# Optimization experiments

Hardware: AMD Instinct MI355X
Metric: run time of the kernel (lower is better)

## Reference

```python
"""Hybrid YOCO-style decoder trunk: forgetting-attention (FoX) layers first, then
multi-head latent attention (MLA, DeepSeek-V3 style) layers that all read ONE shared
compressed K/V computed from the residual stream after the last FoX layer.
Every layer: pre-RMSNorm token mixer + residual, pre-RMSNorm squared-ReLU MLP + residual.
A final RMSNorm closes the trunk.

Inputs:  x (BATCH, SEQ, D_MODEL) float32 plus the learned parameters built in setup_inputs().
Output:  (BATCH, SEQ, D_MODEL).
"""
import jax, jax.numpy as jnp
from jax import lax

D_MODEL = 1024
BATCH = 2
SEQ = 8192
DEPTH = 2

N_A_LAYERS = DEPTH // 2
N_B_LAYERS = DEPTH - N_A_LAYERS
FOX_HEADS = 16
FOX_HEAD_DIM = D_MODEL // FOX_HEADS
FOX_WIDTH = FOX_HEADS * FOX_HEAD_DIM
FOX_IN_COLS = 3 * FOX_WIDTH + FOX_HEADS
MLA_HEADS = 8
QK_NOPE_DIM = 128
QK_ROPE_DIM = 64
V_HEAD_DIM = 128
Q_LORA_RANK = 384
KV_LORA_RANK = 256
ROPE_BASE = 10000.0
D_FF = 4 * D_MODEL
Q_BLOCK = 128
EPS = 1e-6


def rms_norm(x, g):
    xf = x.astype(jnp.float32)
    y = xf * lax.rsqrt(jnp.mean(xf * xf, axis=-1, keepdims=True) + EPS)
    return (y * g.astype(jnp.float32)).astype(x.dtype)


def sq_relu_mlp(h, w_up, w_down):
    return jnp.square(jax.nn.relu(h @ w_up)) @ w_down


def rope_tables(seq_len, dim):
    inv = 1.0 / (ROPE_BASE ** (jnp.arange(0, dim, 2, dtype=jnp.float32) / dim))
    ang = jnp.arange(seq_len, dtype=jnp.float32)[:, None] * inv[None, :]
    return jnp.cos(ang), jnp.sin(ang)


def apply_rope(t, cos, sin):
    cos = cos.astype(t.dtype)
    sin = sin.astype(t.dtype)
    half = t.shape[-1] // 2
    t1, t2 = t[..., :half], t[..., half:]
    return jnp.concatenate([t1 * cos - t2 * sin, t2 * cos + t1 * sin], axis=-1)


def causal_block_attention(logits_fn, q_parts, v):
    """Causal softmax attention swept over 128-query blocks.
    q_parts: tuple of (B, S, ...) query-side arrays; logits_fn(block_parts) -> (B, H, Q_BLOCK, S)
    float32 logits; v: (B, S, H, dv). Returns (B, S, H, dv)."""
    B, S = v.shape[0], v.shape[1]
    nb = S // Q_BLOCK
    blocks = tuple(jnp.moveaxis(t.reshape((B, nb, Q_BLOCK) + t.shape[2:]), 1, 0) for t in q_parts)
    kpos = jnp.arange(S)

    def one_block(args):
        i, qb = args
        logits = logits_fn(qb)
        qpos = i * Q_BLOCK + jnp.arange(Q_BLOCK)
        logits = jnp.where(kpos[None, :] <= qpos[:, None], logits, -jnp.inf)
        p = jax.nn.softmax(logits, axis=-1).astype(v.dtype)
        return jnp.einsum('bhqk,bkhd->bqhd', p, v)

    out = lax.map(one_block, (jnp.arange(nb), blocks))
    return jnp.moveaxis(out, 0, 1).reshape((B, S) + out.shape[3:])


def fox_mixer(h, w_in, b_f, w_out):
    B, S, _ = h.shape
    proj = h @ w_in
    q = proj[..., :FOX_WIDTH].reshape(B, S, FOX_HEADS, FOX_HEAD_DIM)
    k = proj[..., FOX_WIDTH:2 * FOX_WIDTH].reshape(B, S, FOX_HEADS, FOX_HEAD_DIM)
    v = proj[..., 2 * FOX_WIDTH:3 * FOX_WIDTH].reshape(B, S, FOX_HEADS, FOX_HEAD_DIM)
    f_logit = proj[..., 3 * FOX_WIDTH:].astype(jnp.float32) + b_f.astype(jnp.float32)
    cum = jnp.cumsum(jax.nn.log_sigmoid(f_logit), axis=1)
    c_keys = jnp.transpose(cum, (0, 2, 1))
    scale = FOX_HEAD_DIM ** -0.5

    def logits_fn(qb):
        q_blk, c_blk = qb
        s = jnp.einsum('bqhd,bkhd->bhqk', q_blk, k, preferred_element_type=jnp.float32) * scale
        return s + jnp.transpose(c_blk, (0, 2, 1))[..., None] - c_keys[:, :, None, :]

    ctx = causal_block_attention(logits_fn, (q, cum), v)
    return ctx.reshape(B, S, FOX_WIDTH) @ w_out


def mla_shared_kv(stream, kv_norm_g, w_kv_a, kv_a_norm_g, w_kv_b, cos, sin):
    B, S, _ = stream.shape
    src = rms_norm(stream, kv_norm_g)
    kv_a = src @ w_kv_a
    c_kv = rms_norm(kv_a[..., :KV_LORA_RANK], kv_a_norm_g)
    k_rope = apply_rope(kv_a[..., KV_LORA_RANK:], cos, sin)
    kv_b = (c_kv @ w_kv_b).reshape(B, S, MLA_HEADS, QK_NOPE_DIM + V_HEAD_DIM)
    k_nope = kv_b[..., :QK_NOPE_DIM]
    v = kv_b[..., QK_NOPE_DIM:]
    return k_nope, k_rope, v


def mla_mixer(h, w_q_a, q_a_norm_g, w_q_b, w_out, k_nope, k_rope, v, cos, sin):
    B, S, _ = h.shape
    c_q = rms_norm(h @ w_q_a, q_a_norm_g)
    q = (c_q @ w_q_b).reshape(B, S, MLA_HEADS, QK_NOPE_DIM + QK_ROPE_DIM)
    q_nope = q[..., :QK_NOPE_DIM]
    q_rope = apply_rope(q[..., QK_NOPE_DIM:], cos[:, None, :], sin[:, None, :])
    scale = (QK_NOPE_DIM + QK_ROPE_DIM) ** -0.5

    def logits_fn(qb):
        qn, qr = qb
        s = jnp.einsum('bqhd,bkhd->bhqk', qn, k_nope, preferred_element_type=jnp.float32)
        s = s + jnp.einsum('bqhr,bkr->bhqk', qr, k_rope, preferred_element_type=jnp.float32)
        return s * scale

    ctx = causal_block_attention(logits_fn, (q_nope, q_rope), v)
    return ctx.reshape(B, S, MLA_HEADS * V_HEAD_DIM) @ w_out


def setup_inputs(seed: int = 0) -> dict:
    key = jax.random.key(seed)
    ks = jax.random.split(key, 24)

    def w(k, shape, fan_in):
        return jax.random.normal(k, shape, jnp.float32) * (fan_in ** -0.5)

    def gain(k, shape):
        return 1.0 + 0.02 * jax.random.normal(k, shape, jnp.float32)

    return {
        "x": jax.random.normal(ks[0], (BATCH, SEQ, D_MODEL), jnp.float32),
        "norm_mix_g": gain(ks[1], (DEPTH, D_MODEL)),
        "norm_ffn_g": gain(ks[2], (DEPTH, D_MODEL)),
        "fox_w_in": w(ks[3], (N_A_LAYERS, D_MODEL, FOX_IN_COLS), D_MODEL),
        "fox_b_f": 1.0 + 0.1 * jax.random.normal(ks[4], (N_A_LAYERS, FOX_HEADS), jnp.float32),
        "fox_w_out": w(ks[5], (N_A_LAYERS, FOX_WIDTH, D_MODEL), FOX_WIDTH),
        "kv_norm_g": gain(ks[6], (D_MODEL,)),
        "mla_w_kv_a": w(ks[7], (D_MODEL, KV_LORA_RANK + QK_ROPE_DIM), D_MODEL),
        "mla_kv_a_norm_g": gain(ks[8], (KV_LORA_RANK,)),
        "mla_w_kv_b": w(ks[9], (KV_LORA_RANK, MLA_HEADS * (QK_NOPE_DIM + V_HEAD_DIM)), KV_LORA_RANK),
        "mla_w_q_a": w(ks[10], (N_B_LAYERS, D_MODEL, Q_LORA_RANK), D_MODEL),
        "mla_q_a_norm_g": gain(ks[11], (N_B_LAYERS, Q_LORA_RANK)),
        "mla_w_q_b": w(ks[12], (N_B_LAYERS, Q_LORA_RANK, MLA_HEADS * (QK_NOPE_DIM + QK_ROPE_DIM)), Q_LORA_RANK),
        "mla_w_out": w(ks[13], (N_B_LAYERS, MLA_HEADS * V_HEAD_DIM, D_MODEL), MLA_HEADS * V_HEAD_DIM),
        "ffn_w_up": w(ks[14], (DEPTH, D_MODEL, D_FF), D_MODEL),
        "ffn_w_down": w(ks[15], (DEPTH, D_FF, D_MODEL), D_FF),
        "final_norm_g": gain(ks[16], (D_MODEL,)),
    }


def reference(x, norm_mix_g, norm_ffn_g, fox_w_in, fox_b_f, fox_w_out, kv_norm_g,
              mla_w_kv_a, mla_kv_a_norm_g, mla_w_kv_b, mla_w_q_a, mla_q_a_norm_g,
              mla_w_q_b, mla_w_out, ffn_w_up, ffn_w_down, final_norm_g):
    S = x.shape[1]
    cos, sin = rope_tables(S, QK_ROPE_DIM)
    k_nope = k_rope = v_shared = None
    for layer in range(DEPTH):
        h = rms_norm(x, norm_mix_g[layer])
        if layer < N_A_LAYERS:
            x = x + fox_mixer(h, fox_w_in[layer], fox_b_f[layer], fox_w_out[layer])
        else:
            b = layer - N_A_LAYERS
            x = x + mla_mixer(h, mla_w_q_a[b], mla_q_a_norm_g[b], mla_w_q_b[b], mla_w_out[b],
                              k_nope, k_rope, v_shared, cos, sin)
        x = x + sq_relu_mlp(rms_norm(x, norm_ffn_g[layer]), ffn_w_up[layer], ffn_w_down[layer])
        if layer == N_A_LAYERS - 1:
            k_nope, k_rope, v_shared = mla_shared_kv(x, kv_norm_g, mla_w_kv_a, mla_kv_a_norm_g,
                                                     mla_w_kv_b, cos, sin)
    return rms_norm(x, final_norm_g)
```

## Files before the change

kernel.hip:

```cpp
#include <hip/hip_runtime.h>
#include <hip/hip_cooperative_groups.h>
#include <cstdio>
#include <cstdint>
namespace cg = cooperative_groups;
namespace pg8 {
#define PG8_LAS __attribute__((address_space(3)))
typedef unsigned short bf16_t;
typedef short bf16x8 __attribute__((ext_vector_type(8)));
typedef float f32x4 __attribute__((ext_vector_type(4)));
typedef unsigned u32x4 __attribute__((ext_vector_type(4)));
constexpr int BM = 256, BK = 64, HALF = 128, HTB = HALF * BK * 2  , STAGE_BYTES = 8 * HTB, NXCD = 8, WGM = 8;

__host__ __device__ __forceinline__ int lds_byte(int r, int c) { const int st = (r >> 4) * 2 + (c >> 5), rr = r & 15, cc = c & 31, ob = rr * 64 + cc * 2; return st * 1024 + (ob ^ (((ob >> 9) & 1) << 5)); }
__host__ __device__ __forceinline__ void stage_rc(int b, int& R, int& C) { const int st = b / 1024, sb = b % 1024, swz = sb ^ (((sb >> 9) & 1) << 5); R = (st >> 1) * 16 + swz / 64; C = (st & 1) * 32 + (swz % 64) / 2; }
__host__ __device__ __forceinline__ int perm32(int rho) { const int n = rho >> 4, i = rho & 15; return 8 * (i >> 2) + 4 * n + (i & 3); }

struct Unit { int pm, pn; };
struct Gemm { const bf16_t* A; const bf16_t* Bt; int M, N, K; };

struct StaticOrder {
    int nM, nN, nwg, G, c;
    __host__ __device__ void init(int M, int N, int G_, int c_) { nM = M / BM; nN = N / BM; nwg = nM * nN; G = G_; c = c_; }
    __host__ __device__ bool next(int i, Unit& u) const {
        const long L = (long)i * G + c; if (L >= nwg) return false;
        int wgid = (int)L; { const int q = nwg / NXCD, r = nwg % NXCD, xcd = wgid % NXCD, off = wgid / NXCD; wgid = (xcd < r ? xcd * (q + 1) : r * (q + 1) + (xcd - r) * q) + off; }
        const int nig = WGM * nN, gid = wgid / nig, fm = gid * WGM, gsz = (nM - fm) < WGM ? (nM - fm) : WGM;
        u.pm = fm + ((wgid % nig) % gsz); u.pn = (wgid % nig) / gsz; return true;
    }
    __device__ __forceinline__ void a_ready(const Unit&) const {}
    __device__ __forceinline__ void done(const Unit&) const {}
};

__device__ __forceinline__ unsigned cvt_pk_bf16(float lo, float hi) { unsigned r; asm volatile("v_cvt_pk_bf16_f32 %0, %1, %2" : "=v"(r) : "v"(lo), "v"(hi)); return r; }
typedef float f32x2 __attribute__((ext_vector_type(2)));
template <class Epi, class Sched, bool ALIGN_EPI = false, bool SP2 = false>
__device__ __forceinline__ void gemm_phase(PG8_LAS unsigned char* lds, const Gemm g, const Sched& S, const Epi& E) {
    int tid_ = threadIdx.x; asm volatile("" : "+v"(tid_));
    const int tid = tid_, wid = __builtin_amdgcn_readfirstlane(tid >> 6), lane = tid & 63, wr = wid >> 2, wc = wid & 3, fr = lane & 15, fq = lane >> 4;
    const int K = g.K, nt = K / BK;
    unsigned voffA[2], voffB[2];
#pragma unroll
    for (int i = 0; i < 2; ++i) { int R, C; stage_rc(tid * 16 + i * 8192, R, C); const int Rb = Epi::PERM ? ((R & ~31) + perm32(R & 31)) : R;
        voffA[i] = (unsigned)(R * K + C) * 2u; voffB[i] = (unsigned)(Rb * K + C) * 2u; }
    const size_t kstep = (size_t)(BK * 2);
    const size_t hstep = (size_t)HALF * K * 2;
    const size_t tstep = 2 * hstep;
    const unsigned ldsw = (unsigned)wid * 1024u;
    const int aoff = lds_byte(wr * 64 + fr, fq * 8), boff = lds_byte(wc * 32 + fr, fq * 8);
#define PG8_SA(b, h) (((b) * 2 + (h)) * HTB)
#define PG8_SB(b, h) ((4 + (b) * 2 + (h)) * HTB)
#define PG8_STAGE(bufoff, gbase, voff) do { _Pragma("unroll") for (int _i = 0; _i < 2; ++_i) \
        __builtin_amdgcn_global_load_lds((const unsigned*)((const char*)(gbase) + (voff)[_i]), (PG8_LAS unsigned*)(lds + (bufoff) + ldsw + _i * 8192), 16, 0, 0); } while (0)
#define PG8_LDA(dst, b, h) do { _Pragma("unroll") for (int m = 0; m < 4; ++m) _Pragma("unroll") for (int k = 0; k < 2; ++k) dst[m][k] = *(const PG8_LAS bf16x8*)(lds + PG8_SA(b, h) + aoff + m * 2048 + k * 1024); } while (0)
#define PG8_LDB(dst, b, h) do { _Pragma("unroll") for (int n = 0; n < 2; ++n) _Pragma("unroll") for (int k = 0; k < 2; ++k) dst[n][k] = *(const PG8_LAS bf16x8*)(lds + PG8_SB(b, h) + boff + n * 2048 + k * 1024); } while (0)
#define PG8_MMA(ai, bj, At, Bt) do { __builtin_amdgcn_s_setprio(1); _Pragma("unroll") for (int m = 0; m < 4; ++m) _Pragma("unroll") for (int n = 0; n < 2; ++n) _Pragma("unroll") for (int k = 0; k < 2; ++k) \
        acc[ai][bj][m][n] = __builtin_amdgcn_mfma_f32_16x16x32_bf16(Bt[n][k], At[m][k], acc[ai][bj][m][n], 0, 0, 0); __builtin_amdgcn_s_setprio(0); } while (0)
#define PG8_WAIT_V(n) asm volatile("s_waitcnt vmcnt(" #n ")" ::: "memory")
#define PG8_WAIT_L(n) asm volatile("s_waitcnt lgkmcnt(" #n ")" ::: "memory")
#define PG8_BAR __builtin_amdgcn_s_barrier()
#define PG8_SCHED __builtin_amdgcn_sched_barrier(0)
    Unit cur, nxt; int ui = 0;
    if (!S.next(0, cur)) return;
    f32x4 acc[2][2][4][2];
#pragma unroll
    for (int a = 0; a < 2; ++a)
#pragma unroll
        for (int b = 0; b < 2; ++b)
#pragma unroll
            for (int m = 0; m < 4; ++m)
#pragma unroll
                for (int n = 0; n < 2; ++n) acc[a][b][m][n] = (f32x4){0.f, 0.f, 0.f, 0.f};
    bf16x8 At[4][2], B0[2][2], B1[2][2];
    const char* cA = (const char*)g.A + (size_t)cur.pm * tstep; const char* cB = (const char*)g.Bt + (size_t)cur.pn * tstep;
    S.a_ready(cur);
    if constexpr (SP2) {
        PG8_STAGE(PG8_SB(0, 0), cB, voffB); PG8_STAGE(PG8_SB(0, 1), cB + hstep, voffB); PG8_STAGE(PG8_SA(0, 0), cA, voffA); PG8_STAGE(PG8_SA(0, 1), cA + hstep, voffA);
        if (wr == 1) PG8_BAR;
        PG8_WAIT_V(2); PG8_BAR;
        PG8_STAGE(PG8_SB(1, 0), cB + kstep, voffB); PG8_STAGE(PG8_SA(1, 0), cA + kstep, voffA); PG8_STAGE(PG8_SB(1, 1), cB + hstep + kstep, voffB);
        PG8_WAIT_V(6); PG8_BAR;
    } else {
        PG8_STAGE(PG8_SB(0, 0), cB, voffB); PG8_STAGE(PG8_SA(0, 0), cA, voffA); PG8_STAGE(PG8_SB(0, 1), cB + hstep, voffB); PG8_STAGE(PG8_SA(0, 1), cA + hstep, voffA);
        if (wr == 1) PG8_BAR;
        PG8_WAIT_V(4); PG8_BAR;
        PG8_STAGE(PG8_SB(1, 0), cB + kstep, voffB); PG8_STAGE(PG8_SA(1, 0), cA + kstep, voffA); PG8_STAGE(PG8_SB(1, 1), cB + hstep + kstep, voffB);
        PG8_WAIT_V(6); PG8_BAR;
    }
    for (;;) {
        const bool has_next = S.next(ui + 1, nxt);
        const char* nA = has_next ? (const char*)g.A + (size_t)nxt.pm * tstep : cA; const char* nB = has_next ? (const char*)g.Bt + (size_t)nxt.pn * tstep : cB;
#pragma unroll 1
        for (int t = 0; t < nt; t += 2) {
            const bool last = (t == nt - 2);
            const char* a1 = cA + (size_t)(t + 1) * kstep;
            const char* a2 = last ? nA : cA + (size_t)(t + 2) * kstep; const char* b2 = last ? nB : cB + (size_t)(t + 2) * kstep;
            const char* a3 = a2 + kstep; const char* b3 = b2 + kstep;
            if (last && has_next) S.a_ready(nxt);
            if constexpr (SP2) {
            PG8_LDB(B0, 0, 0); PG8_LDB(B1, 0, 1); PG8_SCHED; PG8_LDA(At, 0, 0); PG8_STAGE(PG8_SA(1, 1), a1 + hstep, voffA);
            PG8_WAIT_V(8); PG8_WAIT_L(0); PG8_BAR; PG8_MMA(0, 0, At, B0); PG8_MMA(0, 1, At, B1); PG8_BAR; PG8_SCHED;
            PG8_LDA(At, 0, 1); PG8_STAGE(PG8_SB(0, 0), b2, voffB); PG8_STAGE(PG8_SB(0, 1), b2 + hstep, voffB); PG8_STAGE(PG8_SA(0, 0), a2, voffA);
            PG8_WAIT_V(8); PG8_WAIT_L(0); PG8_BAR; PG8_MMA(1, 0, At, B0); PG8_MMA(1, 1, At, B1); PG8_BAR; PG8_SCHED;
            PG8_LDB(B0, 1, 0); PG8_LDB(B1, 1, 1); PG8_SCHED; PG8_LDA(At, 1, 0); PG8_STAGE(PG8_SA(0, 1), a2 + hstep, voffA);
            PG8_WAIT_V(8); PG8_WAIT_L(0); PG8_BAR; PG8_MMA(0, 0, At, B0); PG8_MMA(0, 1, At, B1); PG8_BAR; PG8_SCHED;
            PG8_LDA(At, 1, 1); PG8_STAGE(PG8_SB(1, 0), b3, voffB); PG8_STAGE(PG8_SB(1, 1), b3 + hstep, voffB); PG8_STAGE(PG8_SA(1, 0), a3, voffA);
            PG8_WAIT_V(8); PG8_WAIT_L(0); PG8_BAR; PG8_MMA(1, 0, At, B0); PG8_MMA(1, 1, At, B1); PG8_BAR; PG8_SCHED;
            } else {
            PG8_LDB(B0, 0, 0); PG8_SCHED; PG8_LDA(At, 0, 0); PG8_STAGE(PG8_SA(1, 1), a1 + hstep, voffA);
            PG8_WAIT_L(8); PG8_BAR; PG8_WAIT_L(0); PG8_MMA(0, 0, At, B0); PG8_BAR; PG8_SCHED;
            PG8_LDB(B1, 0, 1); PG8_STAGE(PG8_SB(0, 0), b2, voffB);
            PG8_BAR; PG8_WAIT_L(0); PG8_MMA(0, 1, At, B1); PG8_BAR;
            PG8_LDA(At, 0, 1); PG8_STAGE(PG8_SA(0, 0), a2, voffA);
            PG8_BAR; PG8_WAIT_L(0); PG8_MMA(1, 0, At, B0); PG8_BAR; PG8_SCHED;
            PG8_STAGE(PG8_SB(0, 1), b2 + hstep, voffB);
            PG8_WAIT_V(6); PG8_BAR; PG8_MMA(1, 1, At, B1); PG8_BAR;
            PG8_LDB(B0, 1, 0); PG8_SCHED; PG8_LDA(At, 1, 0); PG8_STAGE(PG8_SA(0, 1), a2 + hstep, voffA);
            PG8_WAIT_L(8); PG8_BAR; PG8_WAIT_L(0); PG8_MMA(0, 0, At, B0); PG8_BAR; PG8_SCHED;
            PG8_LDB(B1, 1, 1); PG8_STAGE(PG8_SB(1, 0), b3, voffB);
            PG8_BAR; PG8_WAIT_L(0); PG8_MMA(0, 1, At, B1); PG8_BAR;
            PG8_LDA(At, 1, 1); PG8_STAGE(PG8_SA(1, 0), a3, voffA);
            PG8_BAR; PG8_WAIT_L(0); PG8_MMA(1, 0, At, B0); PG8_BAR; PG8_SCHED;
            PG8_STAGE(PG8_SB(1, 1), b3 + hstep, voffB);
            PG8_WAIT_V(6); PG8_BAR; PG8_MMA(1, 1, At, B1); PG8_BAR;
            }
        }
        if constexpr (ALIGN_EPI) { if (wr == 0) PG8_BAR; }
        if constexpr (!Epi::AFTER_DRAIN) { E(acc, cur, wr, wc, fr, fq); S.done(cur); }
        if (!has_next) break;
#pragma unroll
        for (int a = 0; a < 2; ++a)
#pragma unroll
            for (int b = 0; b < 2; ++b)
#pragma unroll
                for (int m = 0; m < 4; ++m)
#pragma unroll
                    for (int n = 0; n < 2; ++n) acc[a][b][m][n] = (f32x4){0.f, 0.f, 0.f, 0.f};
        cur = nxt; cA = nA; cB = nB; ++ui;
        if constexpr (ALIGN_EPI) { if (wr == 1) PG8_BAR; }
    }
    PG8_WAIT_V(0);
    if constexpr (!ALIGN_EPI) { if (wr == 0) PG8_BAR; }
    PG8_BAR;
    if constexpr (Epi::AFTER_DRAIN) { E.fused(acc, cur, wr, wc, fr, fq, lds, wid, lane); S.done(cur); }
#undef PG8_SA
#undef PG8_SB
#undef PG8_STAGE
#undef PG8_LDA
#undef PG8_LDB
#undef PG8_MMA
#undef PG8_WAIT_V
#undef PG8_WAIT_L
#undef PG8_BAR
#undef PG8_SCHED
}
}
namespace pg8 {
typedef unsigned u32x2 __attribute__((ext_vector_type(2)));
constexpr float RMS_EPS = 1e-6f;
__device__ __forceinline__ u32x4 pack8(f32x4 a, f32x4 b) { u32x4 w; w.x = cvt_pk_bf16(a[0], a[1]); w.y = cvt_pk_bf16(a[2], a[3]); w.z = cvt_pk_bf16(b[0], b[1]); w.w = cvt_pk_bf16(b[2], b[3]); return w; }
// ... 450 lines not shown
    asm volatile("s_waitcnt vmcnt(0)" ::: "memory");
    __syncthreads();
    if (threadIdx.x == 0) {
        unsigned* bar = b.bar;
        __builtin_amdgcn_s_waitcnt(0);
        unsigned nloc = b.st[0], nx = b.st[1];
        if (nloc == 0u) { xcd_barrier_complete(bar, b.x, nloc, nx); b.st[0] = nloc; b.st[1] = nx; }
        const unsigned old = xb_add(&bar[XB_XSUB(b.x)], 1u);
        const unsigned gen = old / nloc;
        if (old + 1u == (gen + 1u) * nloc) {
            __builtin_amdgcn_fence(__ATOMIC_RELEASE, "agent");
            asm volatile("s_waitcnt vmcnt(0)" ::: "memory");
            const unsigned og = xb_add(&bar[XB_TOP], 1u);
            const unsigned tg = og / nx;
            if (og + 1u == (tg + 1u) * nx) xb_add(&bar[XB_TOPGEN], 1u);
            else XB_SPIN(xb_ld(&bar[XB_TOPGEN]) == tg, bar);
            __builtin_amdgcn_fence(__ATOMIC_ACQUIRE, "agent");
            xb_add(&bar[XB_XGEN(b.x)], 1u);
            asm volatile("s_waitcnt vmcnt(0)" ::: "memory");
        } else {
            XB_SPIN(xb_ld(&bar[XB_XGEN(b.x)]) == gen, bar);
            __builtin_amdgcn_fence(__ATOMIC_ACQUIRE, "agent");
            asm volatile("s_waitcnt vmcnt(0)" ::: "memory");
        }
    }
    __syncthreads();
}
typedef unsigned short bf16;
typedef unsigned v4u __attribute__((ext_vector_type(4)));
typedef float f32x4 __attribute__((ext_vector_type(4)));
constexpr int NWAVES = 8, M = 16384, SEQ = 8192, D = 1024, FF = 4096;
constexpr float RMS_EPS = 1e-6f;
constexpr float C2_FOX = 0.125f * 1.4426950408889634f;
constexpr float C2_MLA = 0.07216878364870323f * 1.4426950408889634f;
constexpr size_t MiB = 1u << 20;
constexpr size_t WS_CTL = 0, CTL_ZERO_BYTES = 1 * MiB;
constexpr size_t WS_ROPE = 1 * MiB, WS_LF = 3 * MiB, WS_C = 4 * MiB;
constexpr size_t WS_W = 8 * MiB;
constexpr size_t W_FIN = WS_W, W_FOUT = W_FIN + 6 * MiB, W_QKVA = W_FOUT + 2 * MiB, W_KVB = W_QKVA + 2 * MiB, W_QB = W_KVB + 1 * MiB, W_MOUT = W_QB + 2 * MiB,
                 W_UP0 = W_MOUT + 2 * MiB, W_UP1 = W_UP0 + 8 * MiB, W_DN0 = W_UP1 + 8 * MiB, W_DN1 = W_DN0 + 8 * MiB, W_END = W_DN1 + 8 * MiB;
constexpr size_t WS_XB = 56 * MiB;
constexpr size_t WS_H = 88 * MiB;
constexpr size_t WS_MKV = 88 * MiB, WS_MQ = 152 * MiB, WS_MKR = 248 * MiB  , WS_MO = 216 * MiB  , WS_CKV = 234 * MiB, WS_QA = 242 * MiB, WS_END = 254 * MiB;
static_assert(W_END <= WS_XB, "weights");
constexpr int SS_WORDS = 16384;
enum { SS0 = 1, SS1 = 2, SS2 = 3, SSKV = 4, SSQ = 5, SS3 = 6, SS4 = 7 };
constexpr int LDS_BYTES = 147456;

#define LDS_WAIT() asm volatile("s_waitcnt lgkmcnt(0)" ::: "memory")
__device__ __forceinline__ unsigned f2bf(float f) { unsigned u = __builtin_bit_cast(unsigned, f); return (u + 0x7fffu + ((u >> 16) & 1u)) >> 16; }
__device__ __forceinline__ unsigned pk2(float lo, float hi) { return f2bf(lo) | (f2bf(hi) << 16); }
__device__ __forceinline__ float wave_sum(float v) {
#pragma unroll
    for (int o = 1; o < 64; o <<= 1) v += __shfl_xor(v, o);
    return v;
}
__device__ __forceinline__ double wave_sum_d(double v) {
#pragma unroll
    for (int o = 1; o < 64; o <<= 1) { const int thi = __shfl_xor(__double2hiint(v), o), tlo = __shfl_xor(__double2loint(v), o); v += __hiloint2double(thi, tlo); }
    return v;
}
__device__ __forceinline__ void tr_item2(const float* W, int ldw, int srccol  , const float* g, int K, int k0, int n0, bf16* WT, LAS float* scr, int lane) {
    float t[32];
    const float* colp = W + (size_t)(k0 + (lane >> 5)) * ldw + (srccol < 0 ? 0 : srccol);
#pragma unroll
    for (int i = 0; i < 32; ++i) t[i] = colp[(size_t)(2 * i) * ldw];
    const float zf = srccol < 0 ? 0.f : 1.f;
#pragma unroll
    for (int i = 0; i < 32; ++i) scr[(2 * i + (lane >> 5)) * 33 + (lane & 31)] = t[i] * zf;
    const int c = lane & 7;
    f32x4 ga = {1.f, 1.f, 1.f, 1.f}, gb = {1.f, 1.f, 1.f, 1.f};
    if (g) { ga = *(const f32x4*)(g + k0 + 8 * c); gb = *(const f32x4*)(g + k0 + 8 * c + 4); }
    LDS_WAIT(); asm volatile("" ::: "memory");
#pragma unroll
    for (int j = 0; j < 4; ++j) { const int n = (lane >> 3) + 8 * j; const LAS float* sp = scr + (8 * c) * 33 + n;
        v4u o; o.x = pk2(sp[0 * 33] * ga.x, sp[1 * 33] * ga.y); o.y = pk2(sp[2 * 33] * ga.z, sp[3 * 33] * ga.w); o.z = pk2(sp[4 * 33] * gb.x, sp[5 * 33] * gb.y); o.w = pk2(sp[6 * 33] * gb.z, sp[7 * 33] * gb.w);
        *(v4u*)(WT + (size_t)(n0 + n) * K + k0 + 8 * c) = o; }
    LDS_WAIT(); asm volatile("" ::: "memory");
}

namespace pg8 {
struct FlexOrder : StaticOrder {
    int panel, ppm, member;
    __device__ __forceinline__ bool next(int i, Unit& u) const {
        if (panel) { const int pn = member + 4 * i; if (pn >= nN) return false; u.pm = ppm; u.pn = pn; return true; }
        return StaticOrder::next(i, u);
    }
};
}
__device__ __forceinline__ void group_barrier(unsigned* cnt, bool same_l2) {
    asm volatile("s_waitcnt vmcnt(0)" ::: "memory");
    __syncthreads();
    if (threadIdx.x == 0) {
        if (!same_l2) __builtin_amdgcn_fence(__ATOMIC_RELEASE, "agent");
        asm volatile("s_waitcnt vmcnt(0)" ::: "memory");
        __hip_atomic_fetch_add(cnt, 1u, __ATOMIC_RELAXED, __HIP_MEMORY_SCOPE_AGENT);
        unsigned sp = 0u;
        while (__hip_atomic_load(cnt, __ATOMIC_RELAXED, __HIP_MEMORY_SCOPE_AGENT) < 4u) { __builtin_amdgcn_s_sleep(1); if (++sp > (1u << 22)) break; }
        __builtin_amdgcn_fence(__ATOMIC_ACQUIRE, "agent");
        asm volatile("s_waitcnt vmcnt(0)" ::: "memory");
    }
    __syncthreads();
}
#ifndef PROBE_PH
#define PROBE_PH -1
#endif
struct Args { const float* in[17]; float* out; unsigned char* ws; int ph_lo, ph_hi; };

__global__ void __launch_bounds__(NWAVES * 64, 2) yoco_fwd(Args args) {
    extern __shared__ __attribute__((aligned(16))) unsigned char lds[];
    cg::grid_group grid = cg::this_grid();
#define TID_INIT() int tid_ = threadIdx.x; asm volatile("" : "+v"(tid_)); const int tid = tid_, lane = tid & 63, wave = __builtin_amdgcn_readfirstlane(tid >> 6); const int gw = vcu * NWAVES + wave; (void)lane; (void)gw
    const int G = gridDim.x, bx = blockIdx.x;
    for (int u_ = threadIdx.x; u_ < (LDS_BYTES - 131072) / 4; u_ += NWAVES * 64) ((LAS unsigned*)(lds + 131072))[u_] = 0u;
    __syncthreads();
    const XcdBarrier xbar = xcd_barrier_post((unsigned*)(args.ws + WS_CTL) + 4096, (volatile LAS unsigned*)(lds + 131072 + 320) + 8);
    const bool panel_mode = (G == 256);
    const int g_pm = 8 * (bx & 7) + ((bx >> 3) & 7), g_mem = bx >> 6;
    unsigned* const gctl = (unsigned*)(args.ws + WS_CTL + 576 * 1024);
    if (panel_mode && threadIdx.x == 0) __hip_atomic_store(gctl + bx, xb_xcc_id() + 1u, __ATOMIC_RELAXED, __HIP_MEMORY_SCOPE_AGENT);
    bool same_l2 = false;
    const int vcu = (G % 8 == 0) ? (bx % 8) * (G / 8) + bx / 8 : bx;
#define ws (args.ws)
#define x_in (args.in[0])
#define g_mix (args.in[1])
#define g_ffn (args.in[2])
#define w_fin (args.in[3])
#define b_f (args.in[4])
#define w_fout (args.in[5])
#define g_kv (args.in[6])
#define w_kva (args.in[7])
#define g_kva (args.in[8])
#define w_kvb (args.in[9])
#define w_qa (args.in[10])
#define g_qa (args.in[11])
#define w_qb (args.in[12])
#define w_mout (args.in[13])
#define w_up (args.in[14])
#define w_dn (args.in[15])
#define g_fin (args.in[16])
#define out (args.out)
#define ssb ((float*)(ws + WS_CTL))
#define SS(i) (ssb + (size_t)(i) * SS_WORDS)
#define rope ((float*)(ws + WS_ROPE))
#define lf ((float*)(ws + WS_LF))
#define cc ((double*)(ws + WS_C))
#define XB ((bf16*)(ws + WS_XB))
#define FQB ((bf16*)out)
#define FKB ((bf16*)out + (size_t)M * 1024)
#define FVB ((bf16*)(ws + WS_MO))
#define CKVB ((bf16*)out)
#define QAB ((bf16*)out + (size_t)M * 256)
#ifndef STREAM_LO
#define STREAM_LO 0
#endif
#define LOB (STREAM_LO ? (bf16*)out : (bf16*)nullptr)
#define HB ((bf16*)(ws + WS_H))
    const int lo = args.ph_lo, hi_ph = args.ph_hi;
#ifndef PHMASK
#define PHMASK 0xffffffffu
#endif
#define IN(k) (((PHMASK >> (k)) & 1u) && lo <= (k) && (k) < hi_ph)
#define SEAM(k) do { if (IN(k) && IN((k) + 1)) { if (args.ph_lo < 0) grid.sync();   xcd_barrier(xbar); } } while (0)
    const int NGW = G * NWAVES;
#define GSEAM(k) do { if (IN(k) && IN((k) + 1)) { if (panel_mode) group_barrier(gctl + 1024 + ((k) * 64 + g_pm) * 16, same_l2); else xcd_barrier(xbar); } } while (0)
#define FLEX(S, N_) pg8::FlexOrder S; S.init(M, (N_), G, bx); S.panel = panel_mode ? 1 : 0; S.ppm = g_pm; S.member = g_mem

    if (IN(0)) for (int rep_ = 0; rep_ < (PROBE_PH == 0 ? 2 : 1); ++rep_) { TID_INIT();
        LAS float* gwl = (LAS float*)lds;
        for (int i = tid; i < 4 * 1024; i += NWAVES * 64) { const int k = i >> 2, h4 = (i & 3) * 4; const f32x4 w4 = *(const f32x4*)(w_fin + (size_t)k * 3088 + 3072 + h4); const float gk = g_mix[k];
            gwl[(h4 + 0) * 1024 + k] = w4.x * gk; gwl[(h4 + 1) * 1024 + k] = w4.y * gk; gwl[(h4 + 2) * 1024 + k] = w4.z * gk; gwl[(h4 + 3) * 1024 + k] = w4.w * gk; }
        __syncthreads();
        {
            f32x4 v[4], vn[4];
            const int NRW = NGW;
            int m = gw;
            if (m < M) { const f32x4* xr = (const f32x4*)(x_in + (size_t)m * D) + lane;
#pragma unroll
                for (int j = 0; j < 4; ++j) v[j] = xr[64 * j]; }
            for (; m < M; m += NRW) {
                const int mn = m + NRW;
                if (mn < M) { const f32x4* xr = (const f32x4*)(x_in + (size_t)mn * D) + lane;
#pragma unroll
                    for (int j = 0; j < 4; ++j) vn[j] = xr[64 * j]; }
                float s = 0.f;
#pragma unroll
                for (int j = 0; j < 4; ++j) s += (v[j].x * v[j].x + v[j].y * v[j].y) + (v[j].z * v[j].z + v[j].w * v[j].w);
                s = wave_sum(s);
                if (lane == 0) SS(SS0)[m] = s;
                unsigned long long* o8 = (unsigned long long*)(XB + (size_t)m * D) + lane;
#pragma unroll
                for (int j = 0; j < 4; ++j) o8[64 * j] = (unsigned long long)pk2(v[j].x, v[j].y) | ((unsigned long long)pk2(v[j].z, v[j].w) << 32);
                const float rstd = rsqrtf(s * (1.f / D) + RMS_EPS);
                float acc[16];
#pragma unroll
                for (int h = 0; h < 16; ++h) { float d = 0.f;
#pragma unroll
                    for (int j = 0; j < 4; ++j) { const f32x4 w = *(const LAS f32x4*)(gwl + h * 1024 + 256 * j + 4 * lane); d += (v[j].x * w.x + v[j].y * w.y) + (v[j].z * w.z + v[j].w * w.w); }
                    acc[h] = d; if ((h & 3) == 3) asm volatile("" ::: "memory"); }
#pragma unroll
                for (int i = 0; i < 8; ++i) { const bool up = (lane & 32) != 0; const float keep = up ? acc[i + 8] : acc[i], send = up ? acc[i] : acc[i + 8]; acc[i] = keep + __shfl_xor(send, 32); }
#pragma unroll
                for (int i = 0; i < 4; ++i) { const bool up = (lane & 16) != 0; const float keep = up ? acc[i + 4] : acc[i], send = up ? acc[i] : acc[i + 4]; acc[i] = keep + __shfl_xor(send, 16); }
#pragma unroll
                for (int i = 0; i < 2; ++i) { const bool up = (lane & 8) != 0; const float keep = up ? acc[i + 2] : acc[i], send = up ? acc[i] : acc[i + 2]; acc[i] = keep + __shfl_xor(send, 8); }
                { const bool up = (lane & 4) != 0; const float keep = up ? acc[1] : acc[0], send = up ? acc[0] : acc[1]; acc[0] = keep + __shfl_xor(send, 4); }
                acc[0] += __shfl_xor(acc[0], 2); acc[0] += __shfl_xor(acc[0], 1);
                if ((lane & 3) == 0) { const int h = ((lane >> 5) & 1) * 8 + ((lane >> 4) & 1) * 4 + ((lane >> 3) & 1) * 2 + ((lane >> 2) & 1);
                    const float z = acc[0] * rstd + b_f[h]; const float ls = fminf(z, 0.f) - log1pf(expf(-fabsf(z)));
                    lf[(size_t)((m >> 13) * 16 + h) * SEQ + (m & (SEQ - 1))] = ls; }
#pragma unroll
                for (int j = 0; j < 4; ++j) v[j] = vn[j];
            }
        }
        for (int idx = bx * (NWAVES * 64) + tid; idx < SEQ * 32; idx += G * NWAVES * 64) { const int pos = idx >> 5, i = idx & 31;
            const float inv = exp2f(-(float)i * (13.287712379549449f / 32.f)); const float ang = (float)pos * inv;
            double rv = (double)ang * 0.15915494309189535; rv -= __builtin_rint(rv); const float fr = (float)rv;
            rope[2 * idx] = __builtin_amdgcn_cosf(fr); rope[2 * idx + 1] = __builtin_amdgcn_sinf(fr); }
        __syncthreads();
        LAS float* scr = (LAS float*)(lds + wave * 16384);
        constexpr int I0 = 16 * 96, I1 = 16 * 32, I2 = 16 * 24, I3 = 4 * 64, I4 = 6 * 48, I5 = 16 * 32, I6 = 16 * 128, I8 = 64 * 32;
        constexpr int NIT = I0 + I1 + I2 + I3 + I4 + I5 + 2 * I6 + 2 * I8;
        for (int it = gw; it < NIT; it += NGW) { int r = it; const int nl = lane & 31;
#define TR_PLAIN(Wp, ldw_, gp, K_, nblk_, dst_) do { const int k0_ = 64 * (r / (nblk_)), n0_ = 32 * (r % (nblk_)); tr_item2((Wp), (ldw_), n0_ + nl, (gp), (K_), k0_, n0_, (bf16*)(ws + (dst_)), scr, lane); } while (0)
            if (r < I0) { TR_PLAIN(w_fin, 3088, g_mix, 1024, 96, W_FIN); continue; } r -= I0;
            if (r < I1) { TR_PLAIN(w_fout, 1024, nullptr, 1024, 32, W_FOUT); continue; } r -= I1;
            if (r < I2) { const int k0_ = 64 * (r / 24), n0_ = 32 * (r % 24), n_ = n0_ + nl;
                if (n0_ < 256) tr_item2(w_kva, 320, n_, g_kv, 1024, k0_, n0_, (bf16*)(ws + W_QKVA), scr, lane);
                else if (n0_ < 640) tr_item2(w_qa, 384, n_ - 256, g_mix + D, 1024, k0_, n0_, (bf16*)(ws + W_QKVA), scr, lane);
                else if (n0_ < 704) { const int c2 = n_ - 640; tr_item2(w_kva, 320, 256 + (c2 >> 1) + 32 * (c2 & 1), g_kv, 1024, k0_, n0_, (bf16*)(ws + W_QKVA), scr, lane); }
                else tr_item2(w_kva, 320, -1, nullptr, 1024, k0_, n0_, (bf16*)(ws + W_QKVA), scr, lane);
                continue; } r -= I2;
            if (r < I3) { TR_PLAIN(w_kvb, 2048, g_kva, 256, 64, W_KVB); continue; } r -= I3;
            if (r < I4) { const int k0_ = 64 * (r / 48), n0_ = 32 * (r % 48), n_ = n0_ + nl; int src;
                if (n_ < 1024) src = (n_ >> 7) * 192 + (n_ & 127); else { const int q_ = n_ - 1024; src = (q_ >> 6) * 192 + 128 + ((q_ & 63) >> 1) + 32 * (q_ & 1); }
                tr_item2(w_qb, 1536, src, g_qa, 384, k0_, n0_, (bf16*)(ws + W_QB), scr, lane); continue; } r -= I4;
            if (r < I5) { if (!panel_mode) TR_PLAIN(w_mout, 1024, nullptr, 1024, 32, W_MOUT); continue; } r -= I5;
            if (r < I6) { TR_PLAIN(w_up, 4096, g_ffn, 1024, 128, W_UP0); continue; } r -= I6;
            if (r < I6) { if (!panel_mode) TR_PLAIN(w_up + (size_t)D * FF, 4096, g_ffn + D, 1024, 128, W_UP1); continue; } r -= I6;
            if (r < I8) { TR_PLAIN(w_dn, 1024, nullptr, 4096, 32, W_DN0); continue; } r -= I8;
            if (!panel_mode) TR_PLAIN(w_dn + (size_t)FF * D, 1024, nullptr, 4096, 32, W_DN1);
        }
        __syncthreads();
    }
    SEAM(0);
    if (IN(1)) for (int rep_ = 0; rep_ < (PROBE_PH == 1 ? 2 : 1); ++rep_) { TID_INIT();
        LAS double* red = (LAS double*)lds;
        for (int w = bx; w < 256; w += G) { const int bh = w >> 3, ch = w & 7; const float* src = lf + (size_t)bh * SEQ;
            double p = 0.0; { float pv_[14];
#pragma unroll
                for (int k = 0; k < 14; ++k) { const int i = tid + k * (NWAVES * 64); pv_[k] = i < ch * 1024 ? src[i] : 0.f; }
#pragma unroll
                for (int k = 0; k < 14; ++k) p += (double)pv_[k]; }
            p = wave_sum_d(p); if (lane == 0) red[wave] = p;
            __syncthreads();
            double pre = 0.0;
#pragma unroll
            for (int k = 0; k < 8; ++k) pre += red[k];
            const float a = src[ch * 1024 + 2 * tid], b = src[ch * 1024 + 2 * tid + 1]; const double s2 = (double)a + (double)b;
            double inc = s2;
#pragma unroll
            for (int o = 1; o < 64; o <<= 1) { const int thi = __shfl_up(__double2hiint(inc), o), tlo = __shfl_up(__double2loint(inc), o); if (lane >= o) inc += __hiloint2double(thi, tlo); }
            if (lane == 63) red[8 + wave] = inc;
            __syncthreads();
            double woff = 0.0;
#pragma unroll
            for (int k = 0; k < 8; ++k) if (k < wave) woff += red[8 + k];
            const double excl = pre + woff + inc - s2;
            cc[(size_t)bh * SEQ + ch * 1024 + 2 * tid] = excl + (double)a; cc[(size_t)bh * SEQ + ch * 1024 + 2 * tid + 1] = excl + s2;
            __syncthreads();
        }
        pg8::Gemm g{XB, (const bf16*)(ws + W_FIN), M, 3072, 1024}; pg8::StaticOrder S; S.init(M, 3072, G, bx);
        pg8::EpiQKV E{FQB, (size_t)M * 1024, FVB, SS(SS0), C2_FOX, (unsigned*)(ws + WS_CTL + 512 * 1024)};
        pg8::gemm_phase<pg8::EpiQKV, pg8::StaticOrder, true, true>((LAS unsigned char*)lds, g, S, E);
    }
    SEAM(1);
    if (panel_mode) {
        if (threadIdx.x == 0) { const unsigned mine = __hip_atomic_load(gctl + bx, __ATOMIC_RELAXED, __HIP_MEMORY_SCOPE_AGENT); unsigned same = 1u;
#pragma unroll
            for (int m_ = 0; m_ < 4; ++m_) same &= (__hip_atomic_load(gctl + 8 * ((g_pm & 7) + 8 * m_) + (g_pm >> 3), __ATOMIC_RELAXED, __HIP_MEMORY_SCOPE_AGENT) == mine) ? 1u : 0u;
            ((LAS unsigned*)(lds + 131072))[16] = same; }
        __syncthreads();
        same_l2 = ((LAS unsigned*)(lds + 131072))[16] != 0u;
    }
    if (IN(2)) {
        for (int i = 0, idx = vcu; panel_mode ? i < 4 : idx < 1024; ++i, idx += G) { int bh, qb;
            if (panel_mode) { bh = (g_pm >> 5) * 16 + 4 * g_mem + i; qb = g_pm & 31; }
            else { const int k4 = idx >> 8, v = idx & 255, s_ = v & 7; bh = v >> 3; qb = (k4 == 0) ? s_ : (k4 == 1) ? 15 - s_ : (k4 == 2) ? 16 + s_ : 31 - s_; }
            const int b = bh >> 4, h = bh & 15;
            att::Unit U; const size_t ro = (size_t)b * SEQ * 1024 + h * 64;
            U.q[0] = FQB + ro; U.q[1] = U.q[0]; U.qs = 1024;
            U.kA = FKB + ro; U.ksA = 1024; U.kB = U.kA; U.ksB = 1024;
            U.v = FVB + ro; U.vs = 1024;
            U.o = FQB + ro; U.os = 1024; U.c = cc + (size_t)bh * SEQ; U.rtab = nullptr; U.kmax2 = (const unsigned*)(ws + WS_CTL + 512 * 1024) + bh * 2; U.q0 = qb * 256; U.j_lo = 0;
            att::attn_unit<64, 64, true>(U, (char*)lds);
        }
    }
    GSEAM(2);
    if (IN(3)) {
        pg8::Gemm g{FQB, (const bf16*)(ws + W_FOUT), M, 1024, 1024}; FLEX(S, 1024);
        pg8::EpiRes E{STREAM_LO ? x_in : (const float*)nullptr, XB, LOB, SS(SS1)};
        pg8::gemm_phase<pg8::EpiRes, pg8::FlexOrder, true, true>((LAS unsigned char*)lds, g, S, E);
    }
    GSEAM(3);
    if (IN(4)) for (int rep_ = 0; rep_ < (PROBE_PH == 4 ? 2 : 1); ++rep_) {
        pg8::Gemm g{XB, (const bf16*)(ws + W_UP0), M, 4096, 1024}; FLEX(S, 4096);
        pg8::EpiUp E{HB, SS(SS1)};
        pg8::gemm_phase<pg8::EpiUp, pg8::FlexOrder, true, true>((LAS unsigned char*)lds, g, S, E);
    }
    GSEAM(4);
    if (IN(5)) {
        pg8::Gemm g{HB, (const bf16*)(ws + W_DN0), M, 1024, 4096}; FLEX(S, 1024);
        pg8::EpiRes E{nullptr, XB, LOB, SS(SS2)};
        pg8::gemm_phase<pg8::EpiRes, pg8::FlexOrder, true, true>((LAS unsigned char*)lds, g, S, E);
    }
    GSEAM(5);
    if (IN(6) && panel_mode) {
        if (threadIdx.x == 0) { const int dep[3] = {g_pm >> 2, (4096 + 96 * g_pm) >> 8, (4096 + 96 * g_pm + 95) >> 8};
#pragma unroll
            for (int d_ = 0; d_ < 3; ++d_) { const unsigned* c_ = gctl + 1024 + (3 * 64 + dep[d_]) * 16; unsigned sp = 0u;
                while (__hip_atomic_load(c_, __ATOMIC_RELAXED, __HIP_MEMORY_SCOPE_AGENT) < 4u) { __builtin_amdgcn_s_sleep(1); if (++sp > (1u << 22)) break; } } }
        __syncthreads();
    }
    if (IN(6)) {
        if (panel_mode && g_mem == 3) { TID_INIT();
            LAS float* scr = (LAS float*)(lds + wave * 16384); const int nl = lane & 31;
            for (int it = g_pm * NWAVES + wave; it < 512 + 2048 + 2048; it += 64 * NWAVES) { int r = it;
                if (r < 512) { TR_PLAIN(w_mout, 1024, nullptr, 1024, 32, W_MOUT); continue; } r -= 512;
                if (r < 2048) { TR_PLAIN(w_up + (size_t)D * FF, 4096, g_ffn + D, 1024, 128, W_UP1); continue; } r -= 2048;
                TR_PLAIN(w_dn + (size_t)FF * D, 1024, nullptr, 4096, 32, W_DN1); }
            __syncthreads();
        }
        pg8::Gemm g{XB, (const bf16*)(ws + W_QKVA), M, 768, 1024}; FLEX(S, 768);
        pg8::EpiQKVA E{CKVB, QAB, (bf16*)(ws + WS_MKR), SS(SS2), SS(SSKV), SS(SSQ), rope};
        pg8::gemm_phase<pg8::EpiQKVA, pg8::FlexOrder, true, true>((LAS unsigned char*)lds, g, S, E);
    }
    GSEAM(6);
    if (IN(7) && panel_mode) {
        if (threadIdx.x == 0) { const int dep[3] = {g_pm >> 1, (256 + 3 * g_pm) >> 3, (258 + 3 * g_pm) >> 3};
#pragma unroll
            for (int d_ = 0; d_ < 3; ++d_) { const unsigned* c_ = gctl + 1024 + (5 * 64 + dep[d_]) * 16; unsigned sp = 0u;
                while (__hip_atomic_load(c_, __ATOMIC_RELAXED, __HIP_MEMORY_SCOPE_AGENT) < 4u) { __builtin_amdgcn_s_sleep(1); if (++sp > (1u << 22)) break; } } }
        __syncthreads();
    }
    if (IN(7)) for (int rep_ = 0; rep_ < (PROBE_PH == 7 ? 2 : 1); ++rep_) {
        { pg8::Gemm g{CKVB, (const bf16*)(ws + W_KVB), M, 2048, 256}; FLEX(S, 2048);
          pg8::EpiKVB E{(bf16*)(ws + WS_MKV), SS(SSKV)};
          pg8::gemm_phase<pg8::EpiKVB, pg8::FlexOrder, true, true>((LAS unsigned char*)lds, g, S, E); }
        { pg8::Gemm g{QAB, (const bf16*)(ws + W_QB), M, 1536, 384}; FLEX(S, 1536);
          pg8::EpiQB E{(bf16*)(ws + WS_MQ), SS(SSQ), C2_MLA};
          pg8::gemm_phase<pg8::EpiQB, pg8::FlexOrder, false, true>((LAS unsigned char*)lds, g, S, E); }
    }
    SEAM(7);
    if (IN(8)) for (int rep_ = 0; rep_ < (PROBE_PH == 8 ? 2 : 1); ++rep_) {
        for (int i = vcu; i < 512; i += G) { const int k2 = i >> 8, v = i & 255, bh = v >> 4, s = v & 15, b = bh >> 3, h = bh & 7;
            const int qb = (k2 == 0) ? 31 - s : s;
            att::Unit U; const size_t rq = (size_t)b * SEQ * 1536, rk = (size_t)b * SEQ * 2048;
            U.q[0] = (const bf16*)(ws + WS_MQ) + rq + h * 128; U.q[1] = (const bf16*)(ws + WS_MQ) + rq + 1024 + h * 64; U.qs = 1536;
            U.kA = (const bf16*)(ws + WS_MKV) + rk + h * 256; U.ksA = 2048; U.kB = (const bf16*)(ws + WS_MKR) + (size_t)b * SEQ * 64; U.ksB = 64;
            U.v = (const bf16*)(ws + WS_MKV) + rk + h * 256 + 128; U.vs = 2048;
            U.o = (bf16*)(ws + WS_MO) + (size_t)b * SEQ * 1024 + h * 128; U.os = 1024; U.c = nullptr; U.kmax2 = nullptr; U.rtab = rope; U.q0 = qb * 256; U.j_lo = 0;
            att::attn_unit<192, 128, false>(U, (char*)lds);
        }
    }
    SEAM(8);
    if (IN(9)) {
        pg8::Gemm g{(const bf16*)(ws + WS_MO), (const bf16*)(ws + W_MOUT), M, 1024, 1024}; FLEX(S, 1024);
        pg8::EpiRes E{nullptr, XB, LOB, SS(SS3)};
        pg8::gemm_phase<pg8::EpiRes, pg8::FlexOrder, true, true>((LAS unsigned char*)lds, g, S, E);
    }
    GSEAM(9);
    if (IN(10)) {
        pg8::Gemm g{XB, (const bf16*)(ws + W_UP1), M, 4096, 1024}; FLEX(S, 4096);
        pg8::EpiUp E{HB, SS(SS3)};
        pg8::gemm_phase<pg8::EpiUp, pg8::FlexOrder, true, true>((LAS unsigned char*)lds, g, S, E);
    }
    GSEAM(10);
    if (IN(11)) {
        pg8::Gemm g{HB, (const bf16*)(ws + W_DN1), M, 1024, 4096}; FLEX(S, 1024);
        if (G == 256) {
            pg8::EpiResFinal E{XB, LOB, out, SS(SS4), g_fin, (unsigned*)(ws + WS_CTL + 40960)};
            pg8::gemm_phase<pg8::EpiResFinal, pg8::FlexOrder, false, true>((LAS unsigned char*)lds, g, S, E);
        } else {
            pg8::EpiRes E{nullptr, XB, LOB, SS(SS4)};
            pg8::gemm_phase<pg8::EpiRes, pg8::FlexOrder, true, true>((LAS unsigned char*)lds, g, S, E);
            xcd_barrier(xbar);
            TID_INIT();
            if (wave == 0) for (int pm_ = bx; pm_ < M / 256; pm_ += G) for (int rr = 255; rr >= 0; --rr) { const int m = pm_ * 256 + rr;
                const float rstd = rsqrtf(SS(SS4)[m] * (1.f / D) + RMS_EPS); f32x4 v[4];
#pragma unroll
                for (int j = 0; j < 4; ++j) { const size_t e = (size_t)m * D + 256 * j + 4 * lane; const unsigned long long hw = *(const unsigned long long*)(XB + e), lw = STREAM_LO ? *(const unsigned long long*)((const bf16*)out + (size_t)pm_ * 262144 + e) : 0ull;
                    v[j].x = __uint_as_float((unsigned)hw << 16) + __uint_as_float((unsigned)lw << 16); v[j].y = __uint_as_float((unsigned)hw & 0xffff0000u) + __uint_as_float((unsigned)lw & 0xffff0000u);
                    v[j].z = __uint_as_float((unsigned)(hw >> 32) << 16) + __uint_as_float((unsigned)(lw >> 32) << 16); v[j].w = __uint_as_float((unsigned)(hw >> 32) & 0xffff0000u) + __uint_as_float((unsigned)(lw >> 32) & 0xffff0000u); }
                asm volatile("s_waitcnt vmcnt(0)" ::: "memory");
#pragma unroll
                for (int j = 0; j < 4; ++j) *((f32x4*)(out + (size_t)m * D) + 64 * j + lane) = v[j] * rstd * *((const f32x4*)g_fin + 64 * j + lane);
                asm volatile("s_waitcnt vmcnt(0)" ::: "memory"); }
        }
    }
#undef TR_PLAIN
#undef IN
#undef SEAM
#undef GSEAM
#undef FLEX
#undef SS
#undef x_in
#undef g_mix
#undef g_ffn
#undef w_fin
#undef b_f
#undef w_fout
#undef g_kv
#undef w_kva
#undef g_kva
#undef w_kvb
#undef w_qa
#undef g_qa
#undef w_qb
#undef w_mout
#undef w_up
#undef w_dn
#undef g_fin
#undef out
#undef ws
#undef rope
#undef lf
#undef cc
#undef XB
#undef FQB
#undef FKB
#undef FVB
#undef CKVB
#undef QAB
#undef LOB
#undef HB
#undef ssb
}

constexpr int N_PHASES = 12;
#ifndef MK_PER_PHASE
#define MK_PER_PHASE 0
#endif
extern "C" void kernel_launch(void* const* d_in, const int* in_sizes, int n_in, void* d_out, int out_size, void* d_ws, size_t ws_size, hipStream_t stream) {
    static int grid = 0;
    if (grid == 0) {
        if (n_in != 17 || in_sizes[0] != M * D || out_size != M * D || ws_size < WS_END) { fprintf(stderr, "kernel_launch: unexpected shapes (n_in %d, in0 %d, out %d, ws %zu)\n", n_in, n_in > 0 ? in_sizes[0] : -1, out_size, ws_size); grid = -1; return; }
        int dev = 0, cus = 0, per_cu = 0;
        if (hipGetDevice(&dev) != hipSuccess || hipDeviceGetAttribute(&cus, hipDeviceAttributeMultiprocessorCount, dev) != hipSuccess) { grid = -1; return; }
        if (hipFuncSetAttribute((const void*)yoco_fwd, hipFuncAttributeMaxDynamicSharedMemorySize, LDS_BYTES) != hipSuccess) { fprintf(stderr, "kernel_launch: hipFuncSetAttribute failed\n"); grid = -1; return; }
        if (hipOccupancyMaxActiveBlocksPerMultiprocessor(&per_cu, (const void*)yoco_fwd, NWAVES * 64, LDS_BYTES) != hipSuccess || per_cu < 1) { fprintf(stderr, "kernel_launch: occupancy query says %d\n", per_cu); per_cu = 1; }
        (void)hipGetLastError();
        grid = cus * per_cu;
    }
    if (grid < 0) return;
    (void)hipMemsetAsync((char*)d_ws + WS_CTL, 0, CTL_ZERO_BYTES, stream);
    Args a{};
    for (int i = 0; i < 17; ++i) a.in[i] = (const float*)d_in[i];
    a.out = (float*)d_out; a.ws = (unsigned char*)d_ws;
#if MK_PER_PHASE
    for (int p = 0; p < N_PHASES; ++p) { a.ph_lo = p; a.ph_hi = p + 1; hipLaunchKernelGGL(yoco_fwd, dim3(grid), dim3(NWAVES * 64), LDS_BYTES, stream, a); }
#else
    a.ph_lo = 0; a.ph_hi = N_PHASES;
    void* kargs[] = {&a};
    hipError_t e = hipLaunchCooperativeKernel((const void*)yoco_fwd, dim3(grid), dim3(NWAVES * 64), kargs, LDS_BYTES, stream);
    if (e != hipSuccess) fprintf(stderr, "kernel_launch: cooperative launch failed: %s (grid %d)\n", hipGetErrorString(e), grid);
#endif
}
```

Baseline: 1.200 ms.

## Split panel group barriers into arrive and deferred wait before A-tile loads

Replaces the blocking group barrier between GEMM phases with an arrive-only signal. Each workgroup then waits on the counter lazily inside the next GEMM, just before staging its first A tiles. Because the B (weight) tiles are issued before the wait, the weight prefetch overlaps the time spent waiting on peer workgroups. This adds a spin-wait path in the GEMM prologue and relies on the counter protocol staying correct for workgroups whose first unit's pn equals member.

Result: no change. 1.198 ms (-0.2%).

```diff
diff --git a/kernel.hip b/kernel.hip
--- a/kernel.hip
+++ b/kernel.hip
@@ -72,9 +72,11 @@
                 for (int n = 0; n < 2; ++n) acc[a][b][m][n] = (f32x4){0.f, 0.f, 0.f, 0.f};
     bf16x8 At[4][2], B0[2][2], B1[2][2];
     const char* cA = (const char*)g.A + (size_t)cur.pm * tstep; const char* cB = (const char*)g.Bt + (size_t)cur.pn * tstep;
-    S.a_ready(cur);
+    if constexpr (!SP2) S.a_ready(cur);
     if constexpr (SP2) {
-        PG8_STAGE(PG8_SB(0, 0), cB, voffB); PG8_STAGE(PG8_SB(0, 1), cB + hstep, voffB); PG8_STAGE(PG8_SA(0, 0), cA, voffA); PG8_STAGE(PG8_SA(0, 1), cA + hstep, voffA);
+        PG8_STAGE(PG8_SB(0, 0), cB, voffB); PG8_STAGE(PG8_SB(0, 1), cB + hstep, voffB);
+        S.a_ready(cur);
+        PG8_STAGE(PG8_SA(0, 0), cA, voffA); PG8_STAGE(PG8_SA(0, 1), cA + hstep, voffA);
         if (wr == 1) PG8_BAR;
         PG8_WAIT_V(2); PG8_BAR;
         PG8_STAGE(PG8_SB(1, 0), cB + kstep, voffB); PG8_STAGE(PG8_SA(1, 0), cA + kstep, voffA); PG8_STAGE(PG8_SB(1, 1), cB + hstep + kstep, voffB);
@@ -691,9 +693,19 @@
 namespace pg8 {
 struct FlexOrder : StaticOrder {
     int panel, ppm, member;
+    const unsigned* wait_word;
     __device__ __forceinline__ bool next(int i, Unit& u) const {
         if (panel) { const int pn = member + 4 * i; if (pn >= nN) return false; u.pm = ppm; u.pn = pn; return true; }
         return StaticOrder::next(i, u);
+    }
+    __device__ __forceinline__ void a_ready(const Unit& u) const {
+        if (wait_word && u.pn == member) {
+            if (threadIdx.x == 0) { unsigned sp = 0u;
+                while (__hip_atomic_load(wait_word, __ATOMIC_RELAXED, __HIP_MEMORY_SCOPE_AGENT) < 4u) { __builtin_amdgcn_s_sleep(1); if (++sp > (1u << 22)) break; }
+                __builtin_amdgcn_fence(__ATOMIC_ACQUIRE, "agent");
+                asm volatile("s_waitcnt vmcnt(0)" ::: "memory"); }
+            asm volatile("" ::: "memory"); __builtin_amdgcn_s_barrier(); asm volatile("" ::: "memory");
+        }
     }
 };
 }
@@ -710,6 +722,15 @@
         asm volatile("s_waitcnt vmcnt(0)" ::: "memory");
     }
     __syncthreads();
+}
+__device__ __forceinline__ void group_arrive(unsigned* cnt, bool same_l2) {
+    asm volatile("s_waitcnt vmcnt(0)" ::: "memory");
+    __syncthreads();
+    if (threadIdx.x == 0) {
+        if (!same_l2) __builtin_amdgcn_fence(__ATOMIC_RELEASE, "agent");
+        asm volatile("s_waitcnt vmcnt(0)" ::: "memory");
+        __hip_atomic_fetch_add(cnt, 1u, __ATOMIC_RELAXED, __HIP_MEMORY_SCOPE_AGENT);
+    }
 }
 #ifndef PROBE_PH
 #define PROBE_PH -1
@@ -773,7 +794,9 @@
 #define SEAM(k) do { if (IN(k) && IN((k) + 1)) { if (args.ph_lo < 0) grid.sync();   xcd_barrier(xbar); } } while (0)
     const int NGW = G * NWAVES;
 #define GSEAM(k) do { if (IN(k) && IN((k) + 1)) { if (panel_mode) group_barrier(gctl + 1024 + ((k) * 64 + g_pm) * 16, same_l2); else xcd_barrier(xbar); } } while (0)
-#define FLEX(S, N_) pg8::FlexOrder S; S.init(M, (N_), G, bx); S.panel = panel_mode ? 1 : 0; S.ppm = g_pm; S.member = g_mem
+#define FLEX(S, N_) pg8::FlexOrder S; S.init(M, (N_), G, bx); S.panel = panel_mode ? 1 : 0; S.ppm = g_pm; S.member = g_mem; S.wait_word = nullptr
+#define GARRIVE(k) do { if (IN(k) && IN((k) + 1)) { if (panel_mode) group_arrive(gctl + 1024 + ((k) * 64 + g_pm) * 16, same_l2); else xcd_barrier(xbar); } } while (0)
+#define FLEXW(S, N_, k) FLEX(S, N_); S.wait_word = (panel_mode && IN(k) && IN((k) + 1)) ? gctl + 1024 + ((k) * 64 + g_pm) * 16 : nullptr
 
     if (IN(0)) for (int rep_ = 0; rep_ < (PROBE_PH == 0 ? 2 : 1); ++rep_) { TID_INIT();
         LAS float* gwl = (LAS float*)lds;
@@ -905,21 +928,21 @@
             att::attn_unit<64, 64, true>(U, (char*)lds);
         }
     }
-    GSEAM(2);
+    GARRIVE(2);
     if (IN(3)) {
-        pg8::Gemm g{FQB, (const bf16*)(ws + W_FOUT), M, 1024, 1024}; FLEX(S, 1024);
+        pg8::Gemm g{FQB, (const bf16*)(ws + W_FOUT), M, 1024, 1024}; FLEXW(S, 1024, 2);
         pg8::EpiRes E{STREAM_LO ? x_in : (const float*)nullptr, XB, LOB, SS(SS1)};
         pg8::gemm_phase<pg8::EpiRes, pg8::FlexOrder, true, true>((LAS unsigned char*)lds, g, S, E);
     }
-    GSEAM(3);
+    GARRIVE(3);
     if (IN(4)) for (int rep_ = 0; rep_ < (PROBE_PH == 4 ? 2 : 1); ++rep_) {
-        pg8::Gemm g{XB, (const bf16*)(ws + W_UP0), M, 4096, 1024}; FLEX(S, 4096);
+        pg8::Gemm g{XB, (const bf16*)(ws + W_UP0), M, 4096, 1024}; FLEXW(S, 4096, 3);
         pg8::EpiUp E{HB, SS(SS1)};
         pg8::gemm_phase<pg8::EpiUp, pg8::FlexOrder, true, true>((LAS unsigned char*)lds, g, S, E);
     }
-    GSEAM(4);
+    GARRIVE(4);
     if (IN(5)) {
-        pg8::Gemm g{HB, (const bf16*)(ws + W_DN0), M, 1024, 4096}; FLEX(S, 1024);
+        pg8::Gemm g{HB, (const bf16*)(ws + W_DN0), M, 1024, 4096}; FLEXW(S, 1024, 4);
         pg8::EpiRes E{nullptr, XB, LOB, SS(SS2)};
         pg8::gemm_phase<pg8::EpiRes, pg8::FlexOrder, true, true>((LAS unsigned char*)lds, g, S, E);
     }
@@ -978,15 +1001,15 @@
         pg8::EpiRes E{nullptr, XB, LOB, SS(SS3)};
         pg8::gemm_phase<pg8::EpiRes, pg8::FlexOrder, true, true>((LAS unsigned char*)lds, g, S, E);
     }
-    GSEAM(9);
+    GARRIVE(9);
     if (IN(10)) {
-        pg8::Gemm g{XB, (const bf16*)(ws + W_UP1), M, 4096, 1024}; FLEX(S, 4096);
+        pg8::Gemm g{XB, (const bf16*)(ws + W_UP1), M, 4096, 1024}; FLEXW(S, 4096, 9);
         pg8::EpiUp E{HB, SS(SS3)};
         pg8::gemm_phase<pg8::EpiUp, pg8::FlexOrder, true, true>((LAS unsigned char*)lds, g, S, E);
     }
-    GSEAM(10);
+    GARRIVE(10);
     if (IN(11)) {
-        pg8::Gemm g{HB, (const bf16*)(ws + W_DN1), M, 1024, 4096}; FLEX(S, 1024);
+        pg8::Gemm g{HB, (const bf16*)(ws + W_DN1), M, 1024, 4096}; FLEXW(S, 1024, 10);
         if (G == 256) {
             pg8::EpiResFinal E{XB, LOB, out, SS(SS4), g_fin, (unsigned*)(ws + WS_CTL + 40960)};
             pg8::gemm_phase<pg8::EpiResFinal, pg8::FlexOrder, false, true>((LAS unsigned char*)lds, g, S, E);
@@ -1012,6 +1035,8 @@
 #undef SEAM
 #undef GSEAM
 #undef FLEX
+#undef FLEXW
+#undef GARRIVE
 #undef SS
 #undef x_in
 #undef g_mix
```
